# Optimization experiments

Hardware: AMD Instinct MI355X
Metric: run time of the kernel (lower is better)

The kernel has to match this reference:

```python
"""Hybrid bidirectional encoder trunk: parallel HGRN2 (bidirectional gated linear recurrence with state expansion) and FNet (2-D DFT per channel group) branches on one shared pre-normalised input, merged by per-channel sigmoid gates, then one output projection and a residual add; final RMSNorm.

Inputs:  x_prompt (BATCH, SEQ, D_MODEL), x_sample (DEC_BATCH, DEC_SEQ, D_MODEL), weights stacked over DEPTH.
Outputs: (y_prompt (BATCH, SEQ, D_MODEL), y_sample (DEC_BATCH, DEC_SEQ, D_MODEL)).
"""
import jax, jax.numpy as jnp
from jax import lax

D_MODEL = 4096
BATCH = 2
SEQ = 8192
DEPTH = 1
DEC_BATCH = 8
DEC_SEQ = 2048

HG_HEADS = 32
HG_DK = D_MODEL // HG_HEADS
HG_DV = D_MODEL // HG_HEADS
D_A = HG_HEADS * HG_DV
CHUNK = 64
FN_GROUPS = 4
D_B = D_MODEL // 2
FN_CG = D_B // FN_GROUPS
N_IN = 5 * D_A + 2 * D_B + 2 * D_MODEL
EPS = 1e-6


def _rmsnorm(x, g):
    xf = x.astype(jnp.float32)
    y = xf * lax.rsqrt(jnp.mean(xf * xf, axis=-1, keepdims=True) + EPS)
    return (y * g.astype(jnp.float32)).astype(x.dtype)


def _gla_chunkwise(q, k, v, log_f):
    """S_t = diag(f_t) S_{t-1} + k_t v_t^T ; o_t = S_t^T q_t, chunkwise.
    q, k, log_f: (B, L, H, DK); v: (B, L, H, DV) -> o (B, L, H, DV) float32."""
    B, L, H, DK = q.shape
    DV = v.shape[-1]
    n = L // CHUNK

    def to_chunks(t):
        return t.astype(jnp.float32).reshape(B, n, CHUNK, H, t.shape[-1]).transpose(1, 0, 3, 2, 4)

    qc, kc, vc, gc = to_chunks(q), to_chunks(k), to_chunks(v), to_chunks(log_f)
    tri = jnp.tril(jnp.ones((CHUNK, CHUNK), dtype=bool))[None, None, :, :, None]

    def step(S, inp):
        qi, ki, vi, gi = inp
        b = jnp.cumsum(gi, axis=2)
        diff = b[:, :, :, None, :] - b[:, :, None, :, :]
        decay = jnp.exp(jnp.where(tri, diff, -jnp.inf))
        scores = jnp.einsum('bhtk,bhsk,bhtsk->bhts', qi, ki, decay)
        o = (jnp.einsum('bhts,bhsv->bhtv', scores, vi)
             + jnp.einsum('bhtk,bhkv->bhtv', qi * jnp.exp(b), S))
        b_last = b[:, :, -1:, :]
        S_new = (jnp.exp(b_last[:, :, 0, :])[..., None] * S
                 + jnp.einsum('bhsk,bhsv->bhkv', ki * jnp.exp(b_last - b), vi))
        return S_new, o

    S0 = jnp.zeros((B, H, DK, DV), jnp.float32)
    _, oc = lax.scan(step, S0, (qc, kc, vc, gc))
    return oc.transpose(1, 0, 3, 2, 4).reshape(B, L, H, DV)


def _forget(zf, lb):
    """f = lb + (1-lb) sigmoid(z); returns (log f, 1 - f) in float32."""
    zf = zf.astype(jnp.float32)
    f = lb + (1.0 - lb) * jax.nn.sigmoid(zf)
    return jnp.log(f), (1.0 - lb) * jax.nn.sigmoid(-zf)


def _layer(x, g_norm, w_in, lb_fwd, lb_bwd, g_head, w_a, w_b, w_o):
    B, L, _ = x.shape
    h = _rmsnorm(x, g_norm)
    z = h @ w_in
    splits = [D_A, 2 * D_A, 3 * D_A, 4 * D_A, 5 * D_A,
              5 * D_A + D_B, 5 * D_A + 2 * D_B, 5 * D_A + 2 * D_B + D_MODEL]
    q, zf_f, zf_b, i_v, gate_a, u_b, gate_b, m_a, m_b = jnp.split(z, splits, axis=-1)

    heads = lambda t: t.reshape(B, L, HG_HEADS, -1)
    qh = heads(jax.nn.silu(q.astype(jnp.float32)) * (HG_DK ** -0.5))
    vh = heads(i_v.astype(jnp.float32))
    logf_f, k_f = _forget(zf_f, lb_fwd)
    logf_b, k_b = _forget(zf_b, lb_bwd)
    o_f = _gla_chunkwise(qh, heads(k_f), vh, heads(logf_f))
    rev = lambda t: jnp.flip(t, axis=1)
    o_b = rev(_gla_chunkwise(rev(qh), rev(heads(k_b)), rev(vh), rev(heads(logf_b))))
    o = o_f + o_b
    o = o * lax.rsqrt(jnp.mean(o * o, axis=-1, keepdims=True) + EPS) * g_head.astype(jnp.float32)
    a_out = o.reshape(B, L, D_A).astype(x.dtype) * jax.nn.silu(gate_a)
    p_a = a_out @ w_a

    u = u_b.astype(jnp.float32).reshape(B, L, FN_GROUPS, FN_CG)
    fu = jnp.fft.fft2(u, axes=(1, 3), norm="ortho").real.reshape(B, L, D_B)
    b_out = fu.astype(x.dtype) * jax.nn.silu(gate_b)
    p_b = b_out @ w_b

    m = jax.nn.sigmoid(m_a) * p_a + jax.nn.sigmoid(m_b) * p_b
    return x + m @ w_o


def _trunk(x, norm_gain, w_in, lbs_fwd, lbs_bwd, head_norm_gain, w_branch_a, w_branch_b, w_out, final_norm_gain):
    for l in range(DEPTH):
        x = _layer(x, norm_gain[l], w_in[l], lbs_fwd[l], lbs_bwd[l], head_norm_gain[l],
                   w_branch_a[l], w_branch_b[l], w_out[l])
    return _rmsnorm(x, final_norm_gain)


def setup_inputs(seed: int = 0) -> dict:
    key = jax.random.key(seed)
    ks = jax.random.split(key, 12)
    f32 = jnp.float32
    return {
        "x_prompt": jax.random.normal(ks[0], (BATCH, SEQ, D_MODEL), f32),
        "x_sample": jax.random.normal(ks[1], (DEC_BATCH, DEC_SEQ, D_MODEL), f32),
        "norm_gain": 1.0 + 0.02 * jax.random.normal(ks[2], (DEPTH, D_MODEL), f32),
        "w_in": jax.random.normal(ks[3], (DEPTH, D_MODEL, N_IN), f32) * D_MODEL ** -0.5,
        "lower_bounds_fwd": 0.1 * jax.random.normal(ks[4], (DEPTH + 1, D_A), f32),
        "lower_bounds_bwd": 0.1 * jax.random.normal(ks[5], (DEPTH + 1, D_A), f32),
        "head_norm_gain": 1.0 + 0.02 * jax.random.normal(ks[6], (DEPTH, HG_HEADS, HG_DV), f32),
        "w_branch_a": jax.random.normal(ks[7], (DEPTH, D_A, D_MODEL), f32) * D_A ** -0.5,
        "w_branch_b": jax.random.normal(ks[8], (DEPTH, D_B, D_MODEL), f32) * D_B ** -0.5,
        "w_out": jax.random.normal(ks[9], (DEPTH, D_MODEL, D_MODEL), f32) * D_MODEL ** -0.5,
        "final_norm_gain": 1.0 + 0.02 * jax.random.normal(ks[10], (D_MODEL,), f32),
    }


def reference(x_prompt, x_sample, norm_gain, w_in, lower_bounds_fwd, lower_bounds_bwd,
              head_norm_gain, w_branch_a, w_branch_b, w_out, final_norm_gain):
    lbs_fwd = jnp.cumsum(jax.nn.softmax(lower_bounds_fwd.astype(jnp.float32), axis=0), axis=0)
    lbs_bwd = jnp.cumsum(jax.nn.softmax(lower_bounds_bwd.astype(jnp.float32), axis=0), axis=0)
    y_prompt = _trunk(x_prompt, norm_gain, w_in, lbs_fwd, lbs_bwd, head_norm_gain,
                      w_branch_a, w_branch_b, w_out, final_norm_gain)
    y_sample = _trunk(x_sample, norm_gain, w_in, lbs_fwd, lbs_bwd, head_norm_gain,
                      w_branch_a, w_branch_b, w_out, final_norm_gain)
    return (y_prompt, y_sample)
```

## Files before the change

kernel.hip:

```cpp
#include <hip/hip_runtime.h>
#include <cstdio>
#include <cstdint>

#define LAS __attribute__((address_space(3)))
#define GAS __attribute__((address_space(1)))
typedef unsigned short bf16_t;
typedef short bf16x8 __attribute__((ext_vector_type(8)));
typedef short bf16x4 __attribute__((ext_vector_type(4)));
typedef float f32x2 __attribute__((ext_vector_type(2)));
typedef float f32x4 __attribute__((ext_vector_type(4)));
typedef float f32x16 __attribute__((ext_vector_type(16)));
typedef unsigned u32x2 __attribute__((ext_vector_type(2)));
typedef unsigned u32x4 __attribute__((ext_vector_type(4)));

#ifndef MK_N_LAUNCHES
#define MK_N_LAUNCHES 1
#endif
#ifndef GLA_NAIVE
#define GLA_NAIVE 0
#endif

constexpr int D = 4096, TOK = 32768, NPT = 16384, LP = 8192, LSQ = 2048, NH = 32, DH = 128, DB = 2048, CG = 512;
constexpr int C_U = 20480, C_MA = 24576, C_MB = 28672;
constexpr float EPS = 1e-6f;
constexpr int N_PHASES = 10;
constexpr int REP[10] = {1, 1, 1, 1, 1, 1, 1, 1, 1, 1};

constexpr size_t MiB = 1u << 20;
constexpr size_t WS_CTL = 0, CTL_ZERO_BYTES = 1 * MiB;
constexpr size_t WS_LBF = 1 * MiB, WS_LBB = 1 * MiB + 16384;
constexpr size_t WS_WIN = 2 * MiB, WS_WA = 258 * MiB, WS_WB = 290 * MiB, WS_WO = 306 * MiB, WS_H = 338 * MiB;
constexpr size_t WS_Q = 594 * MiB, WS_KF = 850 * MiB, WS_KB = 1106 * MiB, WS_V = 1362 * MiB, WS_GA = 1618 * MiB;
constexpr size_t WS_DFTC = 1874 * MiB, WS_DFTS2 = 1876 * MiB, WS_BOUT = 1892 * MiB, WS_END = 2020 * MiB;
constexpr size_t WS_PA = WS_Q, WS_U = WS_KF, WS_SGB = WS_KF + 128 * MiB, WS_M = WS_KF, WS_ABT = WS_KB, WS_DFTS8 = WS_V, WS_PB = WS_GA;
constexpr size_t ABT_SAMPLE_OFF = (size_t)2 * 2048 * 16384;
constexpr int CW_TMO = 0, CW_BAR = 4096;

constexpr int RING_BYTES = 131072;
constexpr int LDSCTL_OFF = RING_BYTES, MISC_OFF = LDSCTL_OFF + 320;
constexpr int LDS_BYTES = 147456;
constexpr int NWAVES = 8;

typedef __bf16 bf16x2_t __attribute__((ext_vector_type(2)));
__device__ __forceinline__ unsigned cvt_pk_bf16(float lo, float hi) { f32x2 v = {lo, hi}; bf16x2_t b = __builtin_convertvector(v, bf16x2_t); return __builtin_bit_cast(unsigned, b); }
typedef _Float16 half2_t __attribute__((ext_vector_type(2)));
__device__ __forceinline__ unsigned cvt_pk_f16(float lo, float hi) { f32x2 v = {lo, hi}; half2_t b = __builtin_convertvector(v, half2_t); return __builtin_bit_cast(unsigned, b); }
__device__ __forceinline__ f32x2 unpk_f16(unsigned w) { const half2_t b = __builtin_bit_cast(half2_t, w); return __builtin_convertvector(b, f32x2); }
__device__ __forceinline__ float bf_lo(unsigned w) { return __uint_as_float(w << 16); }
__device__ __forceinline__ float bf_hi(unsigned w) { return __uint_as_float(w & 0xffff0000u); }
__device__ __forceinline__ float fexp(float x) { return __builtin_amdgcn_exp2f(x * 1.44269504089f); }
__device__ __forceinline__ float frcp(float x) { return __builtin_amdgcn_rcpf(x); }
__device__ __forceinline__ float fsig(float x) { return frcp(1.f + fexp(-x)); }
__device__ __forceinline__ float fsilu(float x) { return x * fsig(x); }
__device__ __forceinline__ float flog(float x) { return __builtin_amdgcn_logf(x) * 0.69314718056f; }
__device__ __forceinline__ float wave_sum(float v) {
#pragma unroll
    for (int o = 1; o < 64; o <<= 1) v += __shfl_xor(v, o);
    return v;
}
#define LDS_WAIT() asm volatile("s_waitcnt lgkmcnt(0)" ::: "memory")
#define VM_WAIT() asm volatile("s_waitcnt vmcnt(0)" ::: "memory")

namespace pg8 {
constexpr int BM = 256, BK = 64, HALF = 128, HTB = HALF * BK * 2, STAGE_BYTES = 8 * HTB, NXCD = 8, WGM = 8;
__host__ __device__ __forceinline__ int lds_byte(int r, int c) { const int st = (r >> 4) * 2 + (c >> 5), rr = r & 15, cc = c & 31, ob = rr * 64 + cc * 2; return st * 1024 + (ob ^ (((ob >> 9) & 1) << 5)); }
__host__ __device__ __forceinline__ void stage_rc(int b, int& R, int& C) { const int st = b / 1024, sb = b % 1024, swz = sb ^ (((sb >> 9) & 1) << 5); R = (st >> 1) * 16 + swz / 64; C = (st & 1) * 32 + (swz % 64) / 2; }
__host__ __device__ __forceinline__ int perm32(int rho) { const int n = rho >> 4, i = rho & 15; return 8 * (i >> 2) + 4 * n + (i & 3); }

// ... 132 lines not shown
    nloc = mine > 0u ? mine : 1u; nx = cnt > 0u ? cnt : 1u;
}
__device__ __forceinline__ void xcd_barrier(const XcdBarrier& b) {
    asm volatile("s_waitcnt vmcnt(0)" ::: "memory");
    __syncthreads();
    if (threadIdx.x == 0) {
        unsigned* bar = b.bar;
        __builtin_amdgcn_s_waitcnt(0);
        unsigned nloc = b.st[0], nx = b.st[1];
        if (nloc == 0u) { xcd_barrier_complete(bar, b.x, nloc, nx); b.st[0] = nloc; b.st[1] = nx; }
        const unsigned old = xb_add(&bar[XB_XSUB(b.x)], 1u);
        const unsigned gen = old / nloc;
        if (old + 1u == (gen + 1u) * nloc) {
            __builtin_amdgcn_fence(__ATOMIC_RELEASE, "agent");
            asm volatile("s_waitcnt vmcnt(0)" ::: "memory");
            const unsigned og = xb_add(&bar[XB_TOP], 1u);
            const unsigned tg = og / nx;
            if (og + 1u == (tg + 1u) * nx) xb_add(&bar[XB_TOPGEN], 1u);
            else XB_SPIN(xb_ld(&bar[XB_TOPGEN]) == tg, bar);
            __builtin_amdgcn_fence(__ATOMIC_ACQUIRE, "agent");
            xb_add(&bar[XB_XGEN(b.x)], 1u);
            asm volatile("s_waitcnt vmcnt(0)" ::: "memory");
        } else {
            XB_SPIN(xb_ld(&bar[XB_XGEN(b.x)]) == gen, bar);
            __builtin_amdgcn_fence(__ATOMIC_ACQUIRE, "agent");
            asm volatile("s_waitcnt vmcnt(0)" ::: "memory");
        }
    }
    __syncthreads();
}

struct Ctx { unsigned char* ws; const float* xp; const float* xs; float* out; int G, c; };

template <bool F16 = false, class F> __device__ __forceinline__ void epi_store_bf16(const f32x4 (&acc)[2][2][4][2], bf16_t* tile  , size_t ldc, const F& f) {
#pragma unroll
    for (int ai = 0; ai < 2; ++ai)
#pragma unroll
        for (int m = 0; m < 4; ++m) { bf16_t* rowp = tile + (size_t)(ai * 128 + m * 16) * ldc;
#pragma unroll
            for (int bj = 0; bj < 2; ++bj) { f32x4 v0 = acc[ai][bj][m][0], v1 = acc[ai][bj][m][1];
                f(v0, v1, bj, ai * 128 + m * 16);
                u32x4 w;
                if (F16) { w.x = cvt_pk_f16(v0[0], v0[1]); w.y = cvt_pk_f16(v0[2], v0[3]); w.z = cvt_pk_f16(v1[0], v1[1]); w.w = cvt_pk_f16(v1[2], v1[3]); }
                else { w.x = cvt_pk_bf16(v0[0], v0[1]); w.y = cvt_pk_bf16(v0[2], v0[3]); w.z = cvt_pk_bf16(v1[0], v1[1]); w.w = cvt_pk_bf16(v1[2], v1[3]); }
                *(u32x4*)(rowp + bj * 128) = w; } }
}
struct FIdent { __device__ __forceinline__ void operator()(f32x4&, f32x4&, int, int) const {} };
struct FSilu { float s; __device__ __forceinline__ void operator()(f32x4& a, f32x4& b, int, int) const {
#pragma unroll
    for (int e = 0; e < 4; ++e) { a[e] = fsilu(a[e]) * s; b[e] = fsilu(b[e]) * s; } } };
struct FLogF { f32x4 lb[2][2]; __device__ __forceinline__ void operator()(f32x4& a, f32x4& b, int bj, int) const {
#pragma unroll
    for (int e = 0; e < 4; ++e) { const float l0 = lb[bj][0][e], l1 = lb[bj][1][e];
        a[e] = l0 + (1.f - l0) * fsig(a[e]); b[e] = l1 + (1.f - l1) * fsig(b[e]); } } };

struct ProbG1a {
    static constexpr bool PERM = true;
    pg8::StaticOrder S; int lda, ldb, nt; unsigned char* ws;
    __device__ __forceinline__ void init(const Ctx& c) { S.init(TOK, 20480, c.G, c.c); lda = D; ldb = D; nt = D / 64; ws = c.ws; }
    __device__ __forceinline__ bool next(int i, pg8::Unit& u) const { return S.next(i, u); }
    __device__ __forceinline__ void ptrs(const pg8::Unit& u, pg8::Ptrs& q) const {
        q.a0 = (const char*)(ws + WS_H) + (size_t)u.pm * 256 * D * 2; q.a1 = q.a0 + (size_t)128 * D * 2;
        q.b0 = (const char*)(ws + WS_WIN) + (size_t)u.pn * 256 * D * 2; q.b1 = q.b0 + (size_t)128 * D * 2; }
    __device__ __forceinline__ void epi(const f32x4 (&acc)[2][2][4][2], const pg8::Unit& u, int wr, int wc, int fr, int fq) const {
        const int seg = u.pn >> 4, colt = (u.pn & 15) * 256 + wc * 32 + 8 * fq, row0 = u.pm * 256 + wr * 64 + fr;
        bf16_t* tile = (bf16_t*)(ws + WS_Q + (size_t)seg * 256 * MiB) + (size_t)row0 * D + colt;
        if (seg == 0) { FSilu f{0.08838834764831845f}; epi_store_bf16(acc, tile, D, f); }
        else if (seg == 1 || seg == 2) { const float* lb = (const float*)(ws + (seg == 1 ? WS_LBF : WS_LBB)) + colt; FLogF f;
#pragma unroll
            for (int bj = 0; bj < 2; ++bj)
#pragma unroll
                for (int n = 0; n < 2; ++n) f.lb[bj][n] = *(const f32x4*)(lb + bj * 128 + 4 * n);
            epi_store_bf16<true>(acc, tile, D, f); }
        else if (seg == 3) { FIdent f; epi_store_bf16(acc, tile, D, f); }
        else { FSilu f{1.f}; epi_store_bf16(acc, tile, D, f); }
    }
};
struct ProbPlain {
    static constexpr bool PERM = true;
    pg8::StaticOrder S; int lda, ldb, nt; const char* A; const char* B; bf16_t* C; int ldc;
    __device__ __forceinline__ void init(const Ctx& c, const void* A_, const void* B_, void* C_, int N, int K) { S.init(TOK, N, c.G, c.c); lda = K; ldb = K; nt = K / 64; A = (const char*)A_; B = (const char*)B_; C = (bf16_t*)C_; ldc = N; }
    __device__ __forceinline__ bool next(int i, pg8::Unit& u) const { return S.next(i, u); }
    __device__ __forceinline__ void ptrs(const pg8::Unit& u, pg8::Ptrs& q) const {
        q.a0 = A + (size_t)u.pm * 256 * lda * 2; q.a1 = q.a0 + (size_t)128 * lda * 2; q.b0 = B + (size_t)u.pn * 256 * ldb * 2; q.b1 = q.b0 + (size_t)128 * ldb * 2; }
    __device__ __forceinline__ void epi(const f32x4 (&acc)[2][2][4][2], const pg8::Unit& u, int wr, int wc, int fr, int fq) const {
        bf16_t* tile = C + (size_t)(u.pm * 256 + wr * 64 + fr) * ldc + u.pn * 256 + wc * 32 + 8 * fq; FIdent f; epi_store_bf16(acc, tile, ldc, f); }
};
struct ProbG1b {
    static constexpr bool PERM = true;
    pg8::StaticOrder S; int lda, ldb, nt; unsigned char* ws;
    __device__ __forceinline__ void init(const Ctx& c) { S.init(TOK, 4096, c.G, c.c); lda = D; ldb = D; nt = D / 64; ws = c.ws; }
    __device__ __forceinline__ bool next(int i, pg8::Unit& u) const { return S.next(i, u); }
    __device__ __forceinline__ void ptrs(const pg8::Unit& u, pg8::Ptrs& q) const {
        q.a0 = (const char*)(ws + WS_H) + (size_t)u.pm * 256 * D * 2; q.a1 = q.a0 + (size_t)128 * D * 2;
        q.b0 = (const char*)(ws + WS_WIN) + (size_t)(C_U + u.pn * 256) * D * 2; q.b1 = q.b0 + (size_t)128 * D * 2; }
    __device__ __forceinline__ void epi(const f32x4 (&acc)[2][2][4][2], const pg8::Unit& u, int wr, int wc, int fr, int fq) const {
        const int seg = u.pn >> 3, colt = (u.pn & 7) * 256 + wc * 32 + 8 * fq, row0 = u.pm * 256 + wr * 64 + fr;
        bf16_t* tile = (bf16_t*)(ws + (seg ? WS_SGB : WS_U)) + (size_t)row0 * DB + colt;
        if (seg == 0) { FIdent f; epi_store_bf16(acc, tile, DB, f); } else { FSilu f{1.f}; epi_store_bf16(acc, tile, DB, f); }
    }
};
struct ProbDft1 {
    static constexpr bool PERM = true;
    pg8::StaticOrder S; int lda, ldb, nt; unsigned char* ws;
    __device__ __forceinline__ void init(const Ctx& c) { S.init(4096, TOK, c.G, c.c); lda = CG; ldb = DB; nt = CG / 64; ws = c.ws; }
    __device__ __forceinline__ bool next(int i, pg8::Unit& u) const { return S.next(i, u); }
    __device__ __forceinline__ void ptrs(const pg8::Unit& u, pg8::Ptrs& q) const {
        const int g = u.pm >> 2, pmr = u.pm & 3;
        q.a0 = (const char*)(ws + WS_DFTC) + (size_t)pmr * 256 * CG * 2; q.a1 = q.a0 + (size_t)128 * CG * 2;
        q.b0 = (const char*)(ws + WS_U) + ((size_t)u.pn * 256 * DB + (size_t)g * CG) * 2; q.b1 = q.b0 + (size_t)128 * DB * 2; }
    __device__ __forceinline__ void epi(const f32x4 (&acc)[2][2][4][2], const pg8::Unit& u, int wr, int wc, int fr, int fq) const {
        const int g = u.pm >> 2, pmr = u.pm & 3, part = pmr >> 1, j0 = (pmr & 1) * 256 + wr * 64 + fr;
        const int tt = u.pn; size_t base; int L, l0;
        if (tt < 64) { L = LP; base = (size_t)(tt >> 5) * 2048 * (2 * LP); l0 = (tt & 31) * 256; }
        else { const int ts = tt - 64; L = LSQ; base = ABT_SAMPLE_OFF + (size_t)(ts >> 3) * 2048 * (2 * LSQ); l0 = (ts & 7) * 256; }
        bf16_t* tile = (bf16_t*)(ws + WS_ABT) + base + (size_t)(g * CG + j0) * (2 * L) + (size_t)part * L + l0 + wc * 32 + 8 * fq;
        FIdent f; epi_store_bf16(acc, tile, (size_t)2 * L, f);
    }
};
struct FMulG { const bf16_t* g; __device__ __forceinline__ void operator()(f32x4& a, f32x4& b, int bj, int roff) const {
    const u32x4 w = *(const u32x4*)(g + (size_t)roff * DB + bj * 128);
    a[0] *= bf_lo(w.x); a[1] *= bf_hi(w.x); a[2] *= bf_lo(w.y); a[3] *= bf_hi(w.y); b[0] *= bf_lo(w.z); b[1] *= bf_hi(w.z); b[2] *= bf_lo(w.w); b[3] *= bf_hi(w.w); } };
struct ProbDft2 {
    static constexpr bool PERM = true;
    pg8::StaticOrder S; int lda, ldb, nt; unsigned char* ws; int L, lshift; size_t abt_off, dfts_off; int tok0;
    __device__ __forceinline__ void init(const Ctx& c, int sample) { S.init(16384, DB, c.G, c.c); ws = c.ws;
        if (!sample) { L = LP; lshift = 5; abt_off = 0; dfts_off = WS_DFTS8; tok0 = 0; } else { L = LSQ; lshift = 3; abt_off = ABT_SAMPLE_OFF; dfts_off = WS_DFTS2; tok0 = NPT; }
        lda = 2 * L; ldb = 2 * L; nt = 2 * L / 64; }
    __device__ __forceinline__ bool next(int i, pg8::Unit& u) const { return S.next(i, u); }
    __device__ __forceinline__ void ptrs(const pg8::Unit& u, pg8::Ptrs& q) const {
        const int b = u.pm >> lshift, pml = u.pm & ((1 << lshift) - 1);
        q.a0 = (const char*)(ws + dfts_off) + (size_t)pml * 256 * (2 * L) * 2; q.a1 = q.a0 + (size_t)128 * (2 * L) * 2;
        q.b0 = (const char*)(ws + WS_ABT) + (abt_off + (size_t)b * 2048 * (2 * L) + (size_t)u.pn * 256 * (2 * L)) * 2; q.b1 = q.b0 + (size_t)128 * (2 * L) * 2; }
    __device__ __forceinline__ void epi(const f32x4 (&acc)[2][2][4][2], const pg8::Unit& u, int wr, int wc, int fr, int fq) const {
        const size_t off = (size_t)(tok0 + u.pm * 256 + wr * 64 + fr) * DB + u.pn * 256 + wc * 32 + 8 * fq;
        FMulG f{(const bf16_t*)(ws + WS_SGB) + off}; epi_store_bf16(acc, (bf16_t*)(ws + WS_BOUT) + off, DB, f);
    }
};
struct ProbMerge {
    static constexpr bool PERM = true;
    pg8::StaticOrder S; int lda, ldb, nt; unsigned char* ws;
    __device__ __forceinline__ void init(const Ctx& c) { S.init(TOK, 8192, c.G, c.c); lda = D; ldb = D; nt = D / 64; ws = c.ws; }
    __device__ __forceinline__ bool next(int i, pg8::Unit& u) const { return S.next(i, u); }
    __device__ __forceinline__ void ptrs(const pg8::Unit& u, pg8::Ptrs& q) const {
        q.a0 = (const char*)(ws + WS_H) + (size_t)u.pm * 256 * D * 2; q.a1 = q.a0 + (size_t)128 * D * 2;
        q.b0 = (const char*)(ws + WS_WIN) + (size_t)(C_MA + u.pn * 128) * D * 2; q.b1 = (const char*)(ws + WS_WIN) + (size_t)(C_MB + u.pn * 128) * D * 2; }
    __device__ __forceinline__ void epi(const f32x4 (&acc)[2][2][4][2], const pg8::Unit& u, int wr, int wc, int fr, int fq) const {
        const size_t off0 = (size_t)(u.pm * 256 + wr * 64 + fr) * D + u.pn * 128 + wc * 32 + 8 * fq;
        const bf16_t* pa = (const bf16_t*)(ws + WS_PA) + off0; const bf16_t* pb = (const bf16_t*)(ws + WS_PB) + off0; bf16_t* mo = (bf16_t*)(ws + WS_M) + off0;
#pragma unroll
        for (int ai = 0; ai < 2; ++ai)
#pragma unroll
            for (int m = 0; m < 4; ++m) { const size_t ro = (size_t)(ai * 128 + m * 16) * D;
                const u32x4 wa = *(const u32x4*)(pa + ro), wb = *(const u32x4*)(pb + ro);
                const f32x4 a0 = acc[ai][0][m][0], a1 = acc[ai][0][m][1], b0 = acc[ai][1][m][0], b1 = acc[ai][1][m][1];
                float r[8];
                r[0] = fsig(a0[0]) * bf_lo(wa.x) + fsig(b0[0]) * bf_lo(wb.x); r[1] = fsig(a0[1]) * bf_hi(wa.x) + fsig(b0[1]) * bf_hi(wb.x);
                r[2] = fsig(a0[2]) * bf_lo(wa.y) + fsig(b0[2]) * bf_lo(wb.y); r[3] = fsig(a0[3]) * bf_hi(wa.y) + fsig(b0[3]) * bf_hi(wb.y);
                r[4] = fsig(a1[0]) * bf_lo(wa.z) + fsig(b1[0]) * bf_lo(wb.z); r[5] = fsig(a1[1]) * bf_hi(wa.z) + fsig(b1[1]) * bf_hi(wb.z);
                r[6] = fsig(a1[2]) * bf_lo(wa.w) + fsig(b1[2]) * bf_lo(wb.w); r[7] = fsig(a1[3]) * bf_hi(wa.w) + fsig(b1[3]) * bf_hi(wb.w);
                u32x4 w; w.x = cvt_pk_bf16(r[0], r[1]); w.y = cvt_pk_bf16(r[2], r[3]); w.z = cvt_pk_bf16(r[4], r[5]); w.w = cvt_pk_bf16(r[6], r[7]);
                *(u32x4*)(mo + ro) = w; }
    }
};
struct ProbOut {
    static constexpr bool PERM = false;
    pg8::StaticOrder S; int lda, ldb, nt; unsigned char* ws; const float* xp; const float* xs; float* out;
    __device__ __forceinline__ void init(const Ctx& c) { S.init(TOK, D, c.G, c.c); lda = D; ldb = D; nt = D / 64; ws = c.ws; xp = c.xp; xs = c.xs; out = c.out; }
    __device__ __forceinline__ bool next(int i, pg8::Unit& u) const { return S.next(i, u); }
    __device__ __forceinline__ void ptrs(const pg8::Unit& u, pg8::Ptrs& q) const {
        q.a0 = (const char*)(ws + WS_M) + (size_t)u.pm * 256 * D * 2; q.a1 = q.a0 + (size_t)128 * D * 2;
        q.b0 = (const char*)(ws + WS_WO) + (size_t)u.pn * 256 * D * 2; q.b1 = q.b0 + (size_t)128 * D * 2; }
    __device__ __forceinline__ void epi(const f32x4 (&acc)[2][2][4][2], const pg8::Unit& u, int wr, int wc, int fr, int fq) const {
        const int row0 = u.pm * 256 + wr * 64 + fr, col0 = u.pn * 256 + wc * 32 + 4 * fq;
        const float* xb = (u.pm < 64) ? xp + (size_t)row0 * D : xs + (size_t)(row0 - NPT) * D;
        float* ob = out + (size_t)row0 * D;
#pragma unroll
        for (int ai = 0; ai < 2; ++ai)
#pragma unroll
            for (int m = 0; m < 4; ++m) { const size_t ro = (size_t)(ai * 128 + m * 16) * D + col0;
#pragma unroll
                for (int bj = 0; bj < 2; ++bj)
#pragma unroll
                    for (int n = 0; n < 2; ++n) { const f32x4 xv = *(const f32x4*)(xb + ro + bj * 128 + n * 16); *(f32x4*)(ob + ro + bj * 128 + n * 16) = acc[ai][bj][m][n] + xv; } }
    }
};
// ... 220 lines not shown
          } }
#pragma unroll
        for (int i = 0; i < 8; ++i) { asm volatile("" : "+v"(nq[i]), "+v"(nf[i]), "+v"(nv[i])); cq[i] = nq[i]; cf[i] = nf[i]; cv[i] = nv[i]; }
    }
    VM_WAIT(); __syncthreads(); __builtin_amdgcn_fence(__ATOMIC_ACQUIRE, "agent"); VM_WAIT(); __syncthreads();
}
__device__ __forceinline__ void gla_pair_mfma(LAS unsigned char* lds, unsigned char* ws, const float* ghead, int p) {
    int tok0, L, h; gla_pair_info(p, tok0, L, h);
    gla_pass<0>(lds, ws, ghead, tok0, L, h);
    gla_pass<1>(lds, ws, ghead, tok0, L, h);
}

__device__ __forceinline__ void gla_phase(LAS unsigned char* lds, unsigned char* ws, const float* ghead, int vcu, int G) {
#if GLA_NAIVE
#define GLA_PAIR gla_pair_naive
#else
#define GLA_PAIR gla_pair_mfma
#endif
    if (G == 256) { GLA_PAIR(lds, ws, ghead, vcu); if (vcu >= 64 && vcu < 128) GLA_PAIR(lds, ws, ghead, vcu + 192); }
    else { for (int p = vcu; p < 320; p += G) GLA_PAIR(lds, ws, ghead, p); }
}

__device__ __forceinline__ void p0_body(const Args& args, unsigned char* ws, LAS unsigned char* lds, int G, int bx, int tid, int lane, int wave, int gw, int NGW) {
        LAS float* scr = (LAS float*)(lds + wave * 16384);
        const float* w_in = args.in[3]; const float* w_a = args.in[7]; const float* w_b = args.in[8]; const float* w_o = args.in[9];
        constexpr int I_IN = (D / 64) * (32768 / 32), I_A = (D / 64) * (D / 32), I_B = (DB / 64) * (D / 32), I_O = I_A;
        for (int it = gw; it < I_IN + I_A + I_B + I_O; it += NGW) {
            int r = it;
            if (r < I_IN) { p0_transpose_item(w_in, D, 32768, (bf16_t*)(ws + WS_WIN), scr, r, lane); continue; } r -= I_IN;
            if (r < I_A) { p0_transpose_item(w_a, D, D, (bf16_t*)(ws + WS_WA), scr, r, lane); continue; } r -= I_A;
            if (r < I_B) { p0_transpose_item(w_b, DB, D, (bf16_t*)(ws + WS_WB), scr, r, lane); continue; } r -= I_B;
            p0_transpose_item(w_o, D, D, (bf16_t*)(ws + WS_WO), scr, r, lane);
        }
        for (int m = gw; m < TOK; m += NGW) { const float* xr = (m < NPT) ? args.in[0] + (size_t)m * D : args.in[1] + (size_t)(m - NPT) * D;
            rms_row<true>(xr, args.in[2], (bf16_t*)(ws + WS_H) + (size_t)m * D, lane); }
        for (int i = bx * 512 + tid; i < 2 * D; i += G * 512) { const float* lbp = (i < D) ? args.in[4] : args.in[5]; const int c = i & (D - 1);
            const float a0 = lbp[c], a1 = lbp[D + c]; ((float*)(ws + (i < D ? WS_LBF : WS_LBB)))[c] = 1.0f / (1.0f + expf(a1 - a0)); }
        for (int i = bx * 512 + tid; i < 1024 * 512; i += G * 512) { const int r = i >> 9, c = i & 511, j = r & 511, part = r >> 9; const float ph = (float)((j * c) & 511) * (1.f / 512.f);
            const float vv = (part ? __builtin_amdgcn_sinf(ph) : __builtin_amdgcn_cosf(ph)) * 0.04419417382415922f; ((bf16_t*)(ws + WS_DFTC))[i] = (bf16_t)f2bf(vv); }
        }

__global__ void __launch_bounds__(NWAVES * 64, 2) fwd_kernel(Args args) {
    extern __shared__ __attribute__((aligned(16))) unsigned char lds_raw[];
    LAS unsigned char* lds = (LAS unsigned char*)lds_raw;
    volatile LAS unsigned* MISC = (volatile LAS unsigned*)(lds + MISC_OFF);
    const int tid = threadIdx.x, lane = tid & 63, wave = __builtin_amdgcn_readfirstlane(tid >> 6);
    const int G = gridDim.x; const int bx = blockIdx.x; const int vcu = (G % 8 == 0) ? (bx % 8) * (G / 8) + bx / 8 : bx;
    unsigned char* ws = args.ws;
    unsigned* ctl = (unsigned*)(ws + WS_CTL);
    for (int u = tid; u < (LDS_BYTES - LDSCTL_OFF) / 4; u += NWAVES * 64) ((LAS unsigned*)(lds + LDSCTL_OFF))[u] = 0u;
    __syncthreads();
    XcdBarrier bar; bar.bar = ctl + CW_BAR; bar.x = 0; bar.st = nullptr;
    if (MK_N_LAUNCHES == 1) bar = xcd_barrier_post(ctl + CW_BAR, MISC + 8);
    const int lo = args.ph_lo, hi = args.ph_hi;
#define IN(k) (lo <= (k) && (k) < hi)
#define BOTH(k) (IN(k) && IN((k) + 1))
#define RPT(k, ...) do { { __VA_ARGS__ } if constexpr (REP[k] > 1) { __VA_ARGS__ } } while (0);
#define GRID_BAR() do { if (MK_N_LAUNCHES == 1) xcd_barrier(bar); } while (0)
    Ctx cx; cx.ws = ws; cx.xp = args.in[0]; cx.xs = args.in[1]; cx.out = args.out; cx.G = G; cx.c = bx;
    const int gw = vcu * NWAVES + wave, NGW = G * NWAVES;

    if (IN(0)) { RPT(0, p0_body(args, ws, lds, G, bx, tid, lane, wave, gw, NGW);)
        if (BOTH(0)) GRID_BAR();
    }
    if (IN(1)) { RPT(1, ProbG1a P; P.init(cx); pg8::gemm_phase(lds, P);) if (BOTH(1)) GRID_BAR(); }
    if (IN(2)) { gla_phase(lds, ws, args.in[6], vcu, G); if (BOTH(2)) GRID_BAR(); }
    if (IN(3)) { {
        RPT(3, { ProbPlain P; P.init(cx, ws + WS_GA, ws + WS_WA, ws + WS_PA, D, D); pg8::gemm_phase(lds, P); }
        { ProbG1b P; P.init(cx); pg8::gemm_phase(lds, P); })
        for (size_t i = ((size_t)bx * 512 + tid) * 2; i < (size_t)LP * 2 * LP; i += (size_t)G * 1024) { const int lp = (int)(i >> 14), kk = (int)(i & 16383), part = kk >> 13, l = kk & 8191;
            const float p0 = (float)((lp * l) & 8191) * (1.f / 8192.f), p1 = (float)((lp * (l + 1)) & 8191) * (1.f / 8192.f); const float sc = 0.011048543456039806f;
            const float v0 = part ? -__builtin_amdgcn_sinf(p0) : __builtin_amdgcn_cosf(p0), v1 = part ? -__builtin_amdgcn_sinf(p1) : __builtin_amdgcn_cosf(p1);
            *(unsigned*)((bf16_t*)(ws + WS_DFTS8) + i) = cvt_pk_bf16(v0 * sc, v1 * sc); }
        for (size_t i = ((size_t)bx * 512 + tid) * 2; i < (size_t)LSQ * 2 * LSQ; i += (size_t)G * 1024) { const int lp = (int)(i >> 12), kk = (int)(i & 4095), part = kk >> 11, l = kk & 2047;
            const float p0 = (float)((lp * l) & 2047) * (1.f / 2048.f), p1 = (float)((lp * (l + 1)) & 2047) * (1.f / 2048.f); const float sc = 0.022097086912079608f;
            const float v0 = part ? -__builtin_amdgcn_sinf(p0) : __builtin_amdgcn_cosf(p0), v1 = part ? -__builtin_amdgcn_sinf(p1) : __builtin_amdgcn_cosf(p1);
            *(unsigned*)((bf16_t*)(ws + WS_DFTS2) + i) = cvt_pk_bf16(v0 * sc, v1 * sc); }
        }
        if (BOTH(3)) GRID_BAR();
    }
    if (IN(4)) { RPT(4, ProbDft1 P; P.init(cx); pg8::gemm_phase(lds, P);) if (BOTH(4)) GRID_BAR(); }
    if (IN(5)) { RPT(5, { ProbDft2 P; P.init(cx, 0); pg8::gemm_phase(lds, P); } { ProbDft2 P; P.init(cx, 1); pg8::gemm_phase(lds, P); }) if (BOTH(5)) GRID_BAR(); }
    if (IN(6)) { RPT(6, ProbPlain P; P.init(cx, ws + WS_BOUT, ws + WS_WB, ws + WS_PB, D, DB); pg8::gemm_phase(lds, P);) if (BOTH(6)) GRID_BAR(); }
    if (IN(7)) { RPT(7, ProbMerge P; P.init(cx); pg8::gemm_phase(lds, P);) if (BOTH(7)) GRID_BAR(); }
    if (IN(8)) { RPT(8, ProbOut P; P.init(cx); pg8::gemm_phase(lds, P);) if (BOTH(8)) GRID_BAR(); }
    if (IN(9)) { for (int m = gw; m < TOK; m += NGW) rms_row<false>(args.out + (size_t)m * D, args.in[10], args.out + (size_t)m * D, lane); }
#undef IN
#undef BOTH
#undef GRID_BAR
}

extern "C" void kernel_launch(void* const* d_in, const int* in_sizes, int n_in, void* d_out, int out_size, void* d_ws, size_t ws_size, hipStream_t stream) {
    static int grid = 0;
    if (grid == 0) {
        if (n_in != 11 || ws_size < WS_END) { fprintf(stderr, "kernel_launch: need 11 inputs and >= %zu bytes of workspace (got %d, %zu)\n", (size_t)WS_END, n_in, ws_size); grid = -1; return; }
        int dev = 0, cus = 0;
        if (hipGetDevice(&dev) != hipSuccess || hipDeviceGetAttribute(&cus, hipDeviceAttributeMultiprocessorCount, dev) != hipSuccess) { grid = -1; return; }
        if (hipFuncSetAttribute((const void*)fwd_kernel, hipFuncAttributeMaxDynamicSharedMemorySize, LDS_BYTES) != hipSuccess) { fprintf(stderr, "kernel_launch: hipFuncSetAttribute failed\n"); grid = -1; return; }
        int per_cu = 0;
        if (hipOccupancyMaxActiveBlocksPerMultiprocessor(&per_cu, (const void*)fwd_kernel, NWAVES * 64, LDS_BYTES) != hipSuccess || per_cu < 1) fprintf(stderr, "kernel_launch: occupancy query reports %d\n", per_cu);
        (void)hipGetLastError();
        grid = cus;
    }
    if (grid < 0) return;
    (void)hipMemsetAsync((char*)d_ws + WS_CTL, 0, CTL_ZERO_BYTES, stream);
    Args a{};
    for (int i = 0; i < 11; ++i) a.in[i] = (const float*)d_in[i];
    a.out = (float*)d_out; a.ws = (unsigned char*)d_ws;
    if (MK_N_LAUNCHES == 1) { a.ph_lo = 0; a.ph_hi = N_PHASES; hipLaunchKernelGGL(fwd_kernel, dim3(grid), dim3(NWAVES * 64), LDS_BYTES, stream, a); }
    else for (int li = 0; li < N_PHASES; ++li) { a.ph_lo = li; a.ph_hi = li + 1; hipLaunchKernelGGL(fwd_kernel, dim3(grid), dim3(NWAVES * 64), LDS_BYTES, stream, a); }
}
```

Before: 12.20 ms.

## Replace sequence-axis dense DFT with radix-8 twiddle split plus smaller DFT GEMMs

```diff
diff --git a/kernel.hip b/kernel.hip
--- a/kernel.hip
+++ b/kernel.hip
@@ -31,9 +31,10 @@
 constexpr size_t WS_LBF = 1 * MiB, WS_LBB = 1 * MiB + 16384;
 constexpr size_t WS_WIN = 2 * MiB, WS_WA = 258 * MiB, WS_WB = 290 * MiB, WS_WO = 306 * MiB, WS_H = 338 * MiB;
 constexpr size_t WS_Q = 594 * MiB, WS_KF = 850 * MiB, WS_KB = 1106 * MiB, WS_V = 1362 * MiB, WS_GA = 1618 * MiB;
-constexpr size_t WS_DFTC = 1874 * MiB, WS_DFTS2 = 1876 * MiB, WS_BOUT = 1892 * MiB, WS_END = 2020 * MiB;
-constexpr size_t WS_PA = WS_Q, WS_U = WS_KF, WS_SGB = WS_KF + 128 * MiB, WS_M = WS_KF, WS_ABT = WS_KB, WS_DFTS8 = WS_V, WS_PB = WS_GA;
-constexpr size_t ABT_SAMPLE_OFF = (size_t)2 * 2048 * 16384;
+constexpr size_t WS_DFTC = 1874 * MiB, WS_DFTS = 1876 * MiB, WS_DFTS_S = 1880 * MiB, WS_BOUT = 1892 * MiB, WS_END = 2020 * MiB;
+constexpr size_t WS_PA = WS_Q, WS_SGB = WS_KF + 128 * MiB, WS_M = WS_KF, WS_ABT = WS_KB, WS_TU = WS_V, WS_PB = WS_GA;
+constexpr size_t ABT_SEQ_P = (size_t)8 * 2048 * 2 * 1024, ABT_SEQ_S = (size_t)8 * 2048 * 2 * 256;
+__device__ __forceinline__ void row_map(int pm, int wr, int fr, int& tokb, int& L8) { int s0, T; if (pm < 64) { s0 = (pm >> 5) * LP; T = pm & 31; L8 = LP / 8; } else { const int ps = pm - 64; s0 = NPT + (ps >> 3) * LSQ; T = ps & 7; L8 = LSQ / 8; } tokb = s0 + 32 * T + 16 * wr + fr; }
 constexpr int CW_TMO = 0, CW_BAR = 4096;
 
 constexpr int RING_BYTES = 131072;
@@ -232,14 +233,14 @@
 
 struct Ctx { unsigned char* ws; const float* xp; const float* xs; float* out; int G, c; };
 
-template <bool F16 = false, class F> __device__ __forceinline__ void epi_store_bf16(const f32x4 (&acc)[2][2][4][2], bf16_t* tile  , size_t ldc, const F& f) {
+template <bool F16 = false, class F> __device__ __forceinline__ void epi_store_bf16(const f32x4 (&acc)[2][2][4][2], bf16_t* tile  , size_t ldc, const F& f, int ra = 128, int rm = 16) {
 #pragma unroll
     for (int ai = 0; ai < 2; ++ai)
 #pragma unroll
-        for (int m = 0; m < 4; ++m) { bf16_t* rowp = tile + (size_t)(ai * 128 + m * 16) * ldc;
+        for (int m = 0; m < 4; ++m) { bf16_t* rowp = tile + (size_t)(ai * ra + m * rm) * ldc;
 #pragma unroll
             for (int bj = 0; bj < 2; ++bj) { f32x4 v0 = acc[ai][bj][m][0], v1 = acc[ai][bj][m][1];
-                f(v0, v1, bj, ai * 128 + m * 16);
+                f(v0, v1, bj, ai * ra + m * rm);
                 u32x4 w;
                 if (F16) { w.x = cvt_pk_f16(v0[0], v0[1]); w.y = cvt_pk_f16(v0[2], v0[3]); w.z = cvt_pk_f16(v1[0], v1[1]); w.w = cvt_pk_f16(v1[2], v1[3]); }
                 else { w.x = cvt_pk_bf16(v0[0], v0[1]); w.y = cvt_pk_bf16(v0[2], v0[3]); w.z = cvt_pk_bf16(v1[0], v1[1]); w.w = cvt_pk_bf16(v1[2], v1[3]); }
@@ -263,17 +264,17 @@
         q.a0 = (const char*)(ws + WS_H) + (size_t)u.pm * 256 * D * 2; q.a1 = q.a0 + (size_t)128 * D * 2;
         q.b0 = (const char*)(ws + WS_WIN) + (size_t)u.pn * 256 * D * 2; q.b1 = q.b0 + (size_t)128 * D * 2; }
     __device__ __forceinline__ void epi(const f32x4 (&acc)[2][2][4][2], const pg8::Unit& u, int wr, int wc, int fr, int fq) const {
-        const int seg = u.pn >> 4, colt = (u.pn & 15) * 256 + wc * 32 + 8 * fq, row0 = u.pm * 256 + wr * 64 + fr;
+        const int seg = u.pn >> 4, colt = (u.pn & 15) * 256 + wc * 32 + 8 * fq; int row0, L8; row_map(u.pm, wr, fr, row0, L8); const int ra = 4 * L8, rm = L8;
         bf16_t* tile = (bf16_t*)(ws + WS_Q + (size_t)seg * 256 * MiB) + (size_t)row0 * D + colt;
-        if (seg == 0) { FSilu f{0.08838834764831845f}; epi_store_bf16(acc, tile, D, f); }
+        if (seg == 0) { FSilu f{0.08838834764831845f}; epi_store_bf16(acc, tile, D, f, ra, rm); }
         else if (seg == 1 || seg == 2) { const float* lb = (const float*)(ws + (seg == 1 ? WS_LBF : WS_LBB)) + colt; FLogF f;
 #pragma unroll
             for (int bj = 0; bj < 2; ++bj)
 #pragma unroll
                 for (int n = 0; n < 2; ++n) f.lb[bj][n] = *(const f32x4*)(lb + bj * 128 + 4 * n);
-            epi_store_bf16<true>(acc, tile, D, f); }
-        else if (seg == 3) { FIdent f; epi_store_bf16(acc, tile, D, f); }
-        else { FSilu f{1.f}; epi_store_bf16(acc, tile, D, f); }
+            epi_store_bf16<true>(acc, tile, D, f, ra, rm); }
+        else if (seg == 3) { FIdent f; epi_store_bf16(acc, tile, D, f, ra, rm); }
+        else { FSilu f{1.f}; epi_store_bf16(acc, tile, D, f, ra, rm); }
     }
 };
 struct ProbPlain {
@@ -295,27 +296,57 @@
         q.a0 = (const char*)(ws + WS_H) + (size_t)u.pm * 256 * D * 2; q.a1 = q.a0 + (size_t)128 * D * 2;
         q.b0 = (const char*)(ws + WS_WIN) + (size_t)(C_U + u.pn * 256) * D * 2; q.b1 = q.b0 + (size_t)128 * D * 2; }
     __device__ __forceinline__ void epi(const f32x4 (&acc)[2][2][4][2], const pg8::Unit& u, int wr, int wc, int fr, int fq) const {
-        const int seg = u.pn >> 3, colt = (u.pn & 7) * 256 + wc * 32 + 8 * fq, row0 = u.pm * 256 + wr * 64 + fr;
-        bf16_t* tile = (bf16_t*)(ws + (seg ? WS_SGB : WS_U)) + (size_t)row0 * DB + colt;
-        if (seg == 0) { FIdent f; epi_store_bf16(acc, tile, DB, f); } else { FSilu f{1.f}; epi_store_bf16(acc, tile, DB, f); }
+        int row0, L8; row_map(u.pm, wr, fr, row0, L8);
+        if (u.pn >= 8) { const int colt = (u.pn & 7) * 256 + wc * 32 + 8 * fq; bf16_t* tile = (bf16_t*)(ws + WS_SGB) + (size_t)row0 * DB + colt; FSilu f{1.f}; epi_store_bf16(acc, tile, DB, f, 4 * L8, L8); return; }
+        int seq0, lx; { if (u.pm < 64) { seq0 = (u.pm >> 5) * LP; lx = 32 * (u.pm & 31) + 16 * wr + fr; } else { const int ps = u.pm - 64; seq0 = NPT + (ps >> 3) * LSQ; lx = 32 * (ps & 7) + 16 * wr + fr; } }
+        const float ph1 = (float)lx / (float)(8 * L8);
+        const int g = u.pn >> 1, c0 = (u.pn & 1) * 256 + wc * 32 + 8 * fq;
+        bf16_t* tb = (bf16_t*)(ws + WS_TU) + (size_t)(seq0 + lx) * 4096 + g * 1024 + c0;
+        const float r2 = 0.70710678118654752f;
+#pragma unroll
+        for (int bj = 0; bj < 2; ++bj) {
+#pragma unroll
+            for (int n = 0; n < 2; ++n) {
+                float er[4], ei[4], E0[4], E2[4], O0[4], O2[4], sv[4], dv[4];
+#pragma unroll
+                for (int e = 0; e < 4; ++e) {
+                    const float u0 = acc[0][bj][0][n][e], u1 = acc[0][bj][1][n][e], u2 = acc[0][bj][2][n][e], u3 = acc[0][bj][3][n][e], u4 = acc[1][bj][0][n][e], u5 = acc[1][bj][1][n][e], u6 = acc[1][bj][2][n][e], u7 = acc[1][bj][3][n][e];
+                    er[e] = u0 - u4; ei[e] = u6 - u2; E0[e] = (u0 + u4) + (u2 + u6); E2[e] = (u0 + u4) - (u2 + u6);
+                    const float orr = u1 - u5, oi = u7 - u3; O0[e] = (u1 + u5) + (u3 + u7); O2[e] = (u1 + u5) - (u3 + u7);
+                    sv[e] = (orr + oi) * r2; dv[e] = (oi - orr) * r2; }
+#pragma unroll 1
+                for (int k = 0; k < 8; ++k) {
+                    float re[4], im[4]; const float tck = __builtin_amdgcn_cosf(ph1 * (float)k), tsk = __builtin_amdgcn_sinf(ph1 * (float)k);
+#pragma unroll
+                    for (int e = 0; e < 4; ++e) { float xr, xi;
+                        if (k == 0) { xr = E0[e] + O0[e]; xi = 0.f; } else if (k == 4) { xr = E0[e] - O0[e]; xi = 0.f; }
+                        else if (k == 2) { xr = E2[e]; xi = -O2[e]; } else if (k == 6) { xr = E2[e]; xi = O2[e]; }
+                        else if (k == 1) { xr = er[e] + sv[e]; xi = ei[e] + dv[e]; } else if (k == 5) { xr = er[e] - sv[e]; xi = ei[e] - dv[e]; }
+                        else if (k == 3) { xr = er[e] - sv[e]; xi = dv[e] - ei[e]; } else { xr = er[e] + sv[e]; xi = -ei[e] - dv[e]; }
+                        re[e] = xr * tck + xi * tsk; im[e] = xi * tck - xr * tsk; }
+                    const u32x2 wre = (u32x2){cvt_pk_bf16(re[0], re[1]), cvt_pk_bf16(re[2], re[3])}, wim = (u32x2){cvt_pk_bf16(im[0], im[1]), cvt_pk_bf16(im[2], im[3])};
+                    bf16_t* o = tb + (size_t)k * L8 * 4096 + bj * 128 + 4 * n; *(u32x2*)o = wre; *(u32x2*)(o + 512) = wim;
+                }
+            }
+        }
     }
 };
 struct ProbDft1 {
     static constexpr bool PERM = true;
     pg8::StaticOrder S; int lda, ldb, nt; unsigned char* ws;
-    __device__ __forceinline__ void init(const Ctx& c) { S.init(4096, TOK, c.G, c.c); lda = CG; ldb = DB; nt = CG / 64; ws = c.ws; }
+    __device__ __forceinline__ void init(const Ctx& c) { S.init(4096, TOK, c.G, c.c); lda = 1024; ldb = 4096; nt = 16; ws = c.ws; }
     __device__ __forceinline__ bool next(int i, pg8::Unit& u) const { return S.next(i, u); }
     __device__ __forceinline__ void ptrs(const pg8::Unit& u, pg8::Ptrs& q) const {
         const int g = u.pm >> 2, pmr = u.pm & 3;
-        q.a0 = (const char*)(ws + WS_DFTC) + (size_t)pmr * 256 * CG * 2; q.a1 = q.a0 + (size_t)128 * CG * 2;
-        q.b0 = (const char*)(ws + WS_U) + ((size_t)u.pn * 256 * DB + (size_t)g * CG) * 2; q.b1 = q.b0 + (size_t)128 * DB * 2; }
+        q.a0 = (const char*)(ws + WS_DFTC) + (size_t)pmr * 256 * 1024 * 2; q.a1 = q.a0 + (size_t)128 * 1024 * 2;
+        q.b0 = (const char*)(ws + WS_TU) + ((size_t)u.pn * 256 * 4096 + (size_t)g * 1024) * 2; q.b1 = q.b0 + (size_t)128 * 4096 * 2; }
     __device__ __forceinline__ void epi(const f32x4 (&acc)[2][2][4][2], const pg8::Unit& u, int wr, int wc, int fr, int fq) const {
         const int g = u.pm >> 2, pmr = u.pm & 3, part = pmr >> 1, j0 = (pmr & 1) * 256 + wr * 64 + fr;
-        const int tt = u.pn; size_t base; int L, l0;
-        if (tt < 64) { L = LP; base = (size_t)(tt >> 5) * 2048 * (2 * LP); l0 = (tt & 31) * 256; }
-        else { const int ts = tt - 64; L = LSQ; base = ABT_SAMPLE_OFF + (size_t)(ts >> 3) * 2048 * (2 * LSQ); l0 = (ts & 7) * 256; }
-        bf16_t* tile = (bf16_t*)(ws + WS_ABT) + base + (size_t)(g * CG + j0) * (2 * L) + (size_t)part * L + l0 + wc * 32 + 8 * fq;
-        FIdent f; epi_store_bf16(acc, tile, (size_t)2 * L, f);
+        const int tt = u.pn; size_t base; int L8, ky, l0;
+        if (tt < 64) { L8 = LP / 8; base = (size_t)(tt >> 5) * ABT_SEQ_P; ky = (tt & 31) >> 2; l0 = (tt & 3) * 256; }
+        else { const int ts = tt - 64; L8 = LSQ / 8; base = 2 * ABT_SEQ_P + (size_t)(ts >> 3) * ABT_SEQ_S; ky = ts & 7; l0 = 0; }
+        bf16_t* tile = (bf16_t*)(ws + WS_ABT) + base + ((size_t)(ky * 2048 + g * CG + j0) * 2 + part) * L8 + l0 + wc * 32 + 8 * fq;
+        FIdent f; epi_store_bf16(acc, tile, (size_t)2 * L8, f);
     }
 };
 struct FMulG { const bf16_t* g; __device__ __forceinline__ void operator()(f32x4& a, f32x4& b, int bj, int roff) const {
@@ -323,18 +354,19 @@
     a[0] *= bf_lo(w.x); a[1] *= bf_hi(w.x); a[2] *= bf_lo(w.y); a[3] *= bf_hi(w.y); b[0] *= bf_lo(w.z); b[1] *= bf_hi(w.z); b[2] *= bf_lo(w.w); b[3] *= bf_hi(w.w); } };
 struct ProbDft2 {
     static constexpr bool PERM = true;
-    pg8::StaticOrder S; int lda, ldb, nt; unsigned char* ws; int L, lshift; size_t abt_off, dfts_off; int tok0;
-    __device__ __forceinline__ void init(const Ctx& c, int sample) { S.init(16384, DB, c.G, c.c); ws = c.ws;
-        if (!sample) { L = LP; lshift = 5; abt_off = 0; dfts_off = WS_DFTS8; tok0 = 0; } else { L = LSQ; lshift = 3; abt_off = ABT_SAMPLE_OFF; dfts_off = WS_DFTS2; tok0 = NPT; }
-        lda = 2 * L; ldb = 2 * L; nt = 2 * L / 64; }
+    pg8::StaticOrder S; int lda, ldb, nt; unsigned char* ws; int L8, lshift; size_t abt_off, abt_seq, dfts_off; int tok0, L;
+    __device__ __forceinline__ void init(const Ctx& c, int sample) { S.init(2048, 16384, c.G, c.c); ws = c.ws;
+        if (!sample) { L8 = LP / 8; lshift = 2; abt_off = 0; abt_seq = ABT_SEQ_P; dfts_off = WS_DFTS; tok0 = 0; L = LP; } else { L8 = LSQ / 8; lshift = 0; abt_off = 2 * ABT_SEQ_P; abt_seq = ABT_SEQ_S; dfts_off = WS_DFTS_S; tok0 = NPT; L = LSQ; }
+        lda = 2 * L8; ldb = 2 * L8; nt = 2 * L8 / 64; }
     __device__ __forceinline__ bool next(int i, pg8::Unit& u) const { return S.next(i, u); }
     __device__ __forceinline__ void ptrs(const pg8::Unit& u, pg8::Ptrs& q) const {
         const int b = u.pm >> lshift, pml = u.pm & ((1 << lshift) - 1);
-        q.a0 = (const char*)(ws + dfts_off) + (size_t)pml * 256 * (2 * L) * 2; q.a1 = q.a0 + (size_t)128 * (2 * L) * 2;
-        q.b0 = (const char*)(ws + WS_ABT) + (abt_off + (size_t)b * 2048 * (2 * L) + (size_t)u.pn * 256 * (2 * L)) * 2; q.b1 = q.b0 + (size_t)128 * (2 * L) * 2; }
+        q.a0 = (const char*)(ws + dfts_off) + (size_t)pml * 256 * (2 * L8) * 2; q.a1 = q.a0 + (size_t)128 * (2 * L8) * 2;
+        q.b0 = (const char*)(ws + WS_ABT) + (abt_off + (size_t)b * abt_seq + (size_t)u.pn * 256 * (2 * L8)) * 2; q.b1 = q.b0 + (size_t)128 * (2 * L8) * 2; }
     __device__ __forceinline__ void epi(const f32x4 (&acc)[2][2][4][2], const pg8::Unit& u, int wr, int wc, int fr, int fq) const {
-        const size_t off = (size_t)(tok0 + u.pm * 256 + wr * 64 + fr) * DB + u.pn * 256 + wc * 32 + 8 * fq;
-        FMulG f{(const bf16_t*)(ws + WS_SGB) + off}; epi_store_bf16(acc, (bf16_t*)(ws + WS_BOUT) + off, DB, f);
+        const int b = u.pm >> lshift, pml = u.pm & ((1 << lshift) - 1), ky = u.pn >> 3, kx0 = pml * 256 + wr * 64 + fr;
+        const size_t off = (size_t)(tok0 + b * L + 8 * kx0 + ky) * DB + (u.pn & 7) * 256 + wc * 32 + 8 * fq;
+        FMulG f{(const bf16_t*)(ws + WS_SGB) + off}; epi_store_bf16(acc, (bf16_t*)(ws + WS_BOUT) + off, DB, f, 1024, 128);
     }
 };
 struct ProbMerge {
@@ -346,12 +378,13 @@
         q.a0 = (const char*)(ws + WS_H) + (size_t)u.pm * 256 * D * 2; q.a1 = q.a0 + (size_t)128 * D * 2;
         q.b0 = (const char*)(ws + WS_WIN) + (size_t)(C_MA + u.pn * 128) * D * 2; q.b1 = (const char*)(ws + WS_WIN) + (size_t)(C_MB + u.pn * 128) * D * 2; }
     __device__ __forceinline__ void epi(const f32x4 (&acc)[2][2][4][2], const pg8::Unit& u, int wr, int wc, int fr, int fq) const {
-        const size_t off0 = (size_t)(u.pm * 256 + wr * 64 + fr) * D + u.pn * 128 + wc * 32 + 8 * fq;
+        int row0, L8; row_map(u.pm, wr, fr, row0, L8);
+        const size_t off0 = (size_t)row0 * D + u.pn * 128 + wc * 32 + 8 * fq;
         const bf16_t* pa = (const bf16_t*)(ws + WS_PA) + off0; const bf16_t* pb = (const bf16_t*)(ws + WS_PB) + off0; bf16_t* mo = (bf16_t*)(ws + WS_M) + off0;
 #pragma unroll
         for (int ai = 0; ai < 2; ++ai)
 #pragma unroll
-            for (int m = 0; m < 4; ++m) { const size_t ro = (size_t)(ai * 128 + m * 16) * D;
+            for (int m = 0; m < 4; ++m) { const size_t ro = (size_t)((4 * ai + m) * L8) * D;
                 const u32x4 wa = *(const u32x4*)(pa + ro), wb = *(const u32x4*)(pb + ro);
                 const f32x4 a0 = acc[ai][0][m][0], a1 = acc[ai][0][m][1], b0 = acc[ai][1][m][0], b1 = acc[ai][1][m][1];
                 float r[8];
@@ -638,12 +671,19 @@
             if (r < I_B) { p0_transpose_item(w_b, DB, D, (bf16_t*)(ws + WS_WB), scr, r, lane); continue; } r -= I_B;
             p0_transpose_item(w_o, D, D, (bf16_t*)(ws + WS_WO), scr, r, lane);
         }
-        for (int m = gw; m < TOK; m += NGW) { const float* xr = (m < NPT) ? args.in[0] + (size_t)m * D : args.in[1] + (size_t)(m - NPT) * D;
+        for (int m = gw; m < TOK; m += NGW) {
+            const int R = m & 255; int tokb, L8; row_map(m >> 8, (R >> 6) & 1, R & 15, tokb, L8); const int t = tokb + (4 * (R >> 7) + ((R >> 4) & 3)) * L8;
+            const float* xr = (t < NPT) ? args.in[0] + (size_t)t * D : args.in[1] + (size_t)(t - NPT) * D;
             rms_row<true>(xr, args.in[2], (bf16_t*)(ws + WS_H) + (size_t)m * D, lane); }
         for (int i = bx * 512 + tid; i < 2 * D; i += G * 512) { const float* lbp = (i < D) ? args.in[4] : args.in[5]; const int c = i & (D - 1);
             const float a0 = lbp[c], a1 = lbp[D + c]; ((float*)(ws + (i < D ? WS_LBF : WS_LBB)))[c] = 1.0f / (1.0f + expf(a1 - a0)); }
-        for (int i = bx * 512 + tid; i < 1024 * 512; i += G * 512) { const int r = i >> 9, c = i & 511, j = r & 511, part = r >> 9; const float ph = (float)((j * c) & 511) * (1.f / 512.f);
-            const float vv = (part ? __builtin_amdgcn_sinf(ph) : __builtin_amdgcn_cosf(ph)) * 0.04419417382415922f; ((bf16_t*)(ws + WS_DFTC))[i] = (bf16_t)f2bf(vv); }
+        for (int i = bx * 512 + tid; i < 1024 * 1024; i += G * 512) { const int r = i >> 10, kk = i & 1023, j = r & 511, po = r >> 9, c = kk & 511, pl = kk >> 9; const float ph = (float)((j * c) & 511) * (1.f / 512.f);
+            const float cs = __builtin_amdgcn_cosf(ph), sn = __builtin_amdgcn_sinf(ph); const float vv = (po == pl) ? cs : (po ? -sn : sn);
+            ((bf16_t*)(ws + WS_DFTC))[i] = (bf16_t)f2bf(vv * 0.04419417382415922f); }
+        for (int i = bx * 512 + tid; i < 1024 * 2048; i += G * 512) { const int kx = i >> 11, kk = i & 2047, lx = kk & 1023, part = kk >> 10; const float ph = (float)((kx * lx) & 1023) * (1.f / 1024.f);
+            const float vv = (part ? __builtin_amdgcn_sinf(ph) : __builtin_amdgcn_cosf(ph)) * 0.011048543456039806f; ((bf16_t*)(ws + WS_DFTS))[i] = (bf16_t)f2bf(vv); }
+        for (int i = bx * 512 + tid; i < 256 * 512; i += G * 512) { const int kx = i >> 9, kk = i & 511, lx = kk & 255, part = kk >> 8; const float ph = (float)((kx * lx) & 255) * (1.f / 256.f);
+            const float vv = (part ? __builtin_amdgcn_sinf(ph) : __builtin_amdgcn_cosf(ph)) * 0.022097086912079608f; ((bf16_t*)(ws + WS_DFTS_S))[i] = (bf16_t)f2bf(vv); }
         }
 
 __global__ void __launch_bounds__(NWAVES * 64, 2) fwd_kernel(Args args) {
@@ -674,14 +714,6 @@
     if (IN(3)) { {
         RPT(3, { ProbPlain P; P.init(cx, ws + WS_GA, ws + WS_WA, ws + WS_PA, D, D); pg8::gemm_phase(lds, P); }
         { ProbG1b P; P.init(cx); pg8::gemm_phase(lds, P); })
-        for (size_t i = ((size_t)bx * 512 + tid) * 2; i < (size_t)LP * 2 * LP; i += (size_t)G * 1024) { const int lp = (int)(i >> 14), kk = (int)(i & 16383), part = kk >> 13, l = kk & 8191;
-            const float p0 = (float)((lp * l) & 8191) * (1.f / 8192.f), p1 = (float)((lp * (l + 1)) & 8191) * (1.f / 8192.f); const float sc = 0.011048543456039806f;
-            const float v0 = part ? -__builtin_amdgcn_sinf(p0) : __builtin_amdgcn_cosf(p0), v1 = part ? -__builtin_amdgcn_sinf(p1) : __builtin_amdgcn_cosf(p1);
-            *(unsigned*)((bf16_t*)(ws + WS_DFTS8) + i) = cvt_pk_bf16(v0 * sc, v1 * sc); }
-        for (size_t i = ((size_t)bx * 512 + tid) * 2; i < (size_t)LSQ * 2 * LSQ; i += (size_t)G * 1024) { const int lp = (int)(i >> 12), kk = (int)(i & 4095), part = kk >> 11, l = kk & 2047;
-            const float p0 = (float)((lp * l) & 2047) * (1.f / 2048.f), p1 = (float)((lp * (l + 1)) & 2047) * (1.f / 2048.f); const float sc = 0.022097086912079608f;
-            const float v0 = part ? -__builtin_amdgcn_sinf(p0) : __builtin_amdgcn_cosf(p0), v1 = part ? -__builtin_amdgcn_sinf(p1) : __builtin_amdgcn_cosf(p1);
-            *(unsigned*)((bf16_t*)(ws + WS_DFTS2) + i) = cvt_pk_bf16(v0 * sc, v1 * sc); }
         }
         if (BOTH(3)) GRID_BAR();
     }
@@ -690,7 +722,8 @@
     if (IN(6)) { RPT(6, ProbPlain P; P.init(cx, ws + WS_BOUT, ws + WS_WB, ws + WS_PB, D, DB); pg8::gemm_phase(lds, P);) if (BOTH(6)) GRID_BAR(); }
     if (IN(7)) { RPT(7, ProbMerge P; P.init(cx); pg8::gemm_phase(lds, P);) if (BOTH(7)) GRID_BAR(); }
     if (IN(8)) { RPT(8, ProbOut P; P.init(cx); pg8::gemm_phase(lds, P);) if (BOTH(8)) GRID_BAR(); }
-    if (IN(9)) { for (int m = gw; m < TOK; m += NGW) rms_row<false>(args.out + (size_t)m * D, args.in[10], args.out + (size_t)m * D, lane); }
+    if (IN(9)) { int tz = threadIdx.x; asm volatile("" : "+v"(tz)); const int lane9 = tz & 63, gw9 = vcu * NWAVES + __builtin_amdgcn_readfirstlane(tz >> 6);
+        for (int m = gw9; m < TOK; m += NGW) rms_row<false>(args.out + (size_t)m * D, args.in[10], args.out + (size_t)m * D, lane9); }
 #undef IN
 #undef BOTH
 #undef GRID_BAR
```

Measured after the change: 11.50 ms. 5.8% less time.
